# Optimization experiments

Hardware: AMD Instinct MI355X
Metric: run time of the kernel (lower is better)

Reference implementation:

```python
import math
import jax, jax.numpy as jnp
from jax import lax

D_MODEL = 1024
BATCH = 8
SEQ = 2048
DEPTH = 2
DEC_BATCH = 128
DEC_SEQ = 8
PAST_LEN = 16384

N_MIXERS = 2
N_SSM_LAYERS = (DEPTH + 1) // 2
N_POOL_LAYERS = DEPTH // 2
EXPAND = 2
D_INNER = EXPAND * D_MODEL
SSM_HEADDIM = 64
SSM_HEADS = D_INNER // SSM_HEADDIM
SSM_GROUPS = 8
SSM_HEADS_PER_GROUP = SSM_HEADS // SSM_GROUPS
D_STATE = 128
D_CONV = 4
CONV_DIM = D_INNER + 2 * SSM_GROUPS * D_STATE
IN_PROJ_DIM = D_INNER + CONV_DIM + SSM_HEADS
SSD_CHUNK = 128
POOL_WINDOWS = (2, 4, 8, 16)
POOL_GROUPS = len(POOL_WINDOWS)
POOL_GROUP_DIM = D_MODEL // POOL_GROUPS
POOL_BUF = max(POOL_WINDOWS) - 1
N_MEM = 256
XATTN_HEADS = 4
XATTN_HEAD_DIM = D_MODEL // XATTN_HEADS
D_FF = 4 * D_MODEL
EPS = 1e-5


def rmsnorm(x, g):
    xf = x.astype(jnp.float32)
    y = xf * lax.rsqrt(jnp.mean(xf * xf, axis=-1, keepdims=True) + EPS)
    return (y * g.astype(jnp.float32)).astype(x.dtype)


def ssd_scan(xs, dt, a, bm, cm, h0):
    f32 = jnp.float32
    b, L = xs.shape[0], xs.shape[1]
    q = min(SSD_CHUNK, L)
    nc = -(-L // q)
    pad = nc * q - L
    xs, dt, bm, cm = xs.astype(f32), dt.astype(f32), bm.astype(f32), cm.astype(f32)
    if pad:
        pw = lambda t: jnp.pad(t, [(0, 0), (0, pad)] + [(0, 0)] * (t.ndim - 2))
        xs, dt, bm, cm = pw(xs), pw(dt), pw(bm), pw(cm)
    G, R = SSM_GROUPS, SSM_HEADS_PER_GROUP
    x = xs.reshape(b, nc, q, G, R, SSM_HEADDIM)
    d = dt.reshape(b, nc, q, G, R)
    B = bm.reshape(b, nc, q, G, D_STATE)
    C = cm.reshape(b, nc, q, G, D_STATE)
    acs = jnp.cumsum(d * a.astype(f32).reshape(G, R), axis=2)
    causal = jnp.tril(jnp.ones((q, q), dtype=bool))
    seg = acs[:, :, :, None] - acs[:, :, None, :]
    decay = jnp.exp(jnp.where(causal[:, :, None, None], seg, -jnp.inf))
    xdt = x * d[..., None]
    cb = jnp.einsum('bclgn,bcsgn->bclsg', C, B)
    y_diag = jnp.einsum('bclsgr,bcsgrp->bclgrp', cb[..., None] * decay, xdt)
    decay_end = jnp.exp(acs[:, :, -1:] - acs)
    chunk_states = jnp.einsum('bcsgn,bcsgr,bcsgrp->bcgrpn', B, decay_end, xdt)
    chunk_decay = jnp.exp(acs[:, :, -1])

    def step(h, inp):
        st, dec = inp
        return h * dec[..., None, None] + st, h

    h_init = h0.astype(f32).reshape(b, G, R, SSM_HEADDIM, D_STATE)
    h_final, h_prev = lax.scan(step, h_init,
                               (jnp.moveaxis(chunk_states, 1, 0), jnp.moveaxis(chunk_decay, 1, 0)))
    h_prev = jnp.moveaxis(h_prev, 0, 1)
    y_off = jnp.einsum('bclgn,bcgrpn,bclgr->bclgrp', C, h_prev, jnp.exp(acs))
    y = (y_diag + y_off).reshape(b, nc * q, SSM_HEADS, SSM_HEADDIM)[:, :L]
    return y, h_final.reshape(b, SSM_HEADS, SSM_HEADDIM, D_STATE)


def mamba_mixer(u, conv_buf, ssm_state, w_in, conv_w, conv_b, dt_bias, a_log, d_skip, norm_gated, w_out):
    b, L, _ = u.shape
    zxbcdt = u @ w_in
    z = zxbcdt[..., :D_INNER]
    xbc = zxbcdt[..., D_INNER:D_INNER + CONV_DIM]
    dt_raw = zxbcdt[..., D_INNER + CONV_DIM:]
    xpad = jnp.concatenate([conv_buf.astype(xbc.dtype), xbc], axis=1)
    conv = conv_b + sum(xpad[:, k:k + L] * conv_w[k] for k in range(D_CONV))
    xbc_act = jax.nn.silu(conv)
    new_conv = xpad[:, L:]
    xs = xbc_act[..., :D_INNER].reshape(b, L, SSM_HEADS, SSM_HEADDIM)
    bm = xbc_act[..., D_INNER:D_INNER + SSM_GROUPS * D_STATE].reshape(b, L, SSM_GROUPS, D_STATE)
    cm = xbc_act[..., D_INNER + SSM_GROUPS * D_STATE:].reshape(b, L, SSM_GROUPS, D_STATE)
    dt = jax.nn.softplus(dt_raw.astype(jnp.float32) + dt_bias.astype(jnp.float32))
    a = -jnp.exp(a_log.astype(jnp.float32))
    y, new_state = ssd_scan(xs, dt, a, bm, cm, ssm_state)
    y = y + d_skip.astype(jnp.float32)[:, None] * xs.astype(jnp.float32)
    yg = y.reshape(b, L, D_INNER) * jax.nn.silu(z.astype(jnp.float32))
    yg = yg.reshape(b, L, SSM_GROUPS, D_INNER // SSM_GROUPS)
    yg = yg * lax.rsqrt(jnp.mean(yg * yg, axis=-1, keepdims=True) + EPS)
    yg = yg.reshape(b, L, D_INNER) * norm_gated.astype(jnp.float32)
    out = yg.astype(u.dtype) @ w_out
    return out, new_conv, new_state.astype(ssm_state.dtype)


def pool_mixer(u, buf, pos0, w_pool, pool_scale):
    b, L, D = u.shape
    uf = u.astype(jnp.float32)
    ext = jnp.concatenate([buf.astype(jnp.float32), uf], axis=1)
    cs = jnp.concatenate([jnp.zeros((b, 1, D), jnp.float32), jnp.cumsum(ext, axis=1)], axis=1)
    pos = pos0 + jnp.arange(L)
    W = POOL_BUF + 1
    outs = []
    for g, w in enumerate(POOL_WINDOWS):
        sl = slice(g * POOL_GROUP_DIM, (g + 1) * POOL_GROUP_DIM)
        win_sum = cs[:, W:W + L, sl] - cs[:, W - w:W - w + L, sl]
        cnt = jnp.minimum(pos + 1, w).astype(jnp.float32)[None, :, None]
        outs.append(win_sum / cnt)
    pooled = jnp.concatenate(outs, axis=-1) - uf
    mixed = jnp.einsum('blgc,gcd->blgd', pooled.reshape(b, L, POOL_GROUPS, POOL_GROUP_DIM),
                       w_pool.astype(jnp.float32)).reshape(b, L, D)
    out = (mixed * pool_scale.astype(jnp.float32)).astype(u.dtype)
    return out, ext[:, L:].astype(u.dtype)


def mem_kv(mem, g_mem, w_k, w_v):
    b, m, _ = mem.shape
    mn = rmsnorm(mem, g_mem)
    k = (mn @ w_k).reshape(b, m, XATTN_HEADS, XATTN_HEAD_DIM)
    v = (mn @ w_v).reshape(b, m, XATTN_HEADS, XATTN_HEAD_DIM)
    return k, v


def cross_attn(h, k, v, w_q, w_o):
    b, L, _ = h.shape
    q = (h @ w_q).reshape(b, L, XATTN_HEADS, XATTN_HEAD_DIM)
    s = jnp.einsum('blhd,bmhd->bhlm', q.astype(jnp.float32), k.astype(jnp.float32)) * (XATTN_HEAD_DIM ** -0.5)
    p = jax.nn.softmax(s, axis=-1)
    o = jnp.einsum('bhlm,bmhd->blhd', p, v.astype(jnp.float32)).reshape(b, L, D_MODEL)
    return o.astype(h.dtype) @ w_o


def sq_relu_mlp(h, w_up, w_down):
    a = jax.nn.relu(h @ w_up)
    return (a * a) @ w_down


def setup_inputs(seed: int = 0) -> dict:
    key = jax.random.key(seed)
    ks = jax.random.split(key, 32)
    f32 = jnp.float32
    nrm = lambda k, shape, s: jax.random.normal(k, shape, f32) * s
    gain = lambda k, shape: 1.0 + 0.1 * jax.random.normal(k, shape, f32)
    kv_shape = (DEPTH, DEC_BATCH, N_MEM, XATTN_HEADS, XATTN_HEAD_DIM)
    dt0 = jnp.exp(jax.random.uniform(ks[16], (N_SSM_LAYERS, SSM_HEADS), f32, math.log(1e-3), math.log(1e-1)))
    return {
        'x_prompt': nrm(ks[0], (BATCH, SEQ, D_MODEL), 1.0),
        'x_sample': nrm(ks[1], (DEC_BATCH, DEC_SEQ, D_MODEL), 1.0),
        'cache_mem_k': nrm(ks[2], kv_shape, 1.0),
        'cache_mem_v': nrm(ks[3], kv_shape, 1.0),
        'state_ssm': nrm(ks[4], (N_SSM_LAYERS, DEC_BATCH, SSM_HEADS, SSM_HEADDIM, D_STATE), 0.1),
        'state_conv': nrm(ks[5], (N_SSM_LAYERS, DEC_BATCH, D_CONV - 1, CONV_DIM), 1.0),
        'state_pool': nrm(ks[6], (N_POOL_LAYERS, DEC_BATCH, POOL_BUF, D_MODEL), 1.0),
        'mem_prompt': nrm(ks[7], (BATCH, N_MEM, D_MODEL), 1.0),
        'norm_mix': gain(ks[8], (DEPTH, D_MODEL)),
        'norm_xattn': gain(ks[9], (DEPTH, D_MODEL)),
        'norm_mem': gain(ks[10], (DEPTH, D_MODEL)),
        'norm_mlp': gain(ks[11], (DEPTH, D_MODEL)),
        'norm_final': gain(ks[12], (D_MODEL,)),
        'w_in': nrm(ks[13], (N_SSM_LAYERS, D_MODEL, IN_PROJ_DIM), D_MODEL ** -0.5),
        'conv_w': nrm(ks[14], (N_SSM_LAYERS, D_CONV, CONV_DIM), D_CONV ** -0.5),
        'conv_b': nrm(ks[15], (N_SSM_LAYERS, CONV_DIM), 0.01),
        'dt_bias': dt0 + jnp.log(-jnp.expm1(-dt0)),
        'a_log': jnp.log(jax.random.uniform(ks[17], (N_SSM_LAYERS, SSM_HEADS), f32, 1.0, 16.0)),
        'd_skip': gain(ks[18], (N_SSM_LAYERS, SSM_HEADS)),
        'norm_gated': gain(ks[19], (N_SSM_LAYERS, D_INNER)),
        'w_out': nrm(ks[20], (N_SSM_LAYERS, D_INNER, D_MODEL), D_INNER ** -0.5),
        'w_pool': nrm(ks[21], (N_POOL_LAYERS, POOL_GROUPS, POOL_GROUP_DIM, POOL_GROUP_DIM), POOL_GROUP_DIM ** -0.5),
        'pool_scale': gain(ks[22], (N_POOL_LAYERS, D_MODEL)),
        'w_xq': nrm(ks[23], (DEPTH, D_MODEL, D_MODEL), D_MODEL ** -0.5),
        'w_xk': nrm(ks[24], (DEPTH, D_MODEL, D_MODEL), D_MODEL ** -0.5),
        'w_xv': nrm(ks[25], (DEPTH, D_MODEL, D_MODEL), D_MODEL ** -0.5),
        'w_xo': nrm(ks[26], (DEPTH, D_MODEL, D_MODEL), D_MODEL ** -0.5),
        'w_up': nrm(ks[27], (DEPTH, D_MODEL, D_FF), D_MODEL ** -0.5),
        'w_down': nrm(ks[28], (DEPTH, D_FF, D_MODEL), D_FF ** -0.5),
    }


def reference(x_prompt, x_sample, cache_mem_k, cache_mem_v, state_ssm, state_conv, state_pool, mem_prompt,
              norm_mix, norm_xattn, norm_mem, norm_mlp, norm_final,
              w_in, conv_w, conv_b, dt_bias, a_log, d_skip, norm_gated, w_out,
              w_pool, pool_scale, w_xq, w_xk, w_xv, w_xo, w_up, w_down):
    xp, xs = x_prompt, x_sample
    bp = x_prompt.shape[0]
    mk_p, mv_p = [], []
    ssm_p, conv_p, pool_p = [], [], []
    ssm_s, conv_s, pool_s = [], [], []
    for i in range(DEPTH):
        j = i // N_MIXERS
        hp = rmsnorm(xp, norm_mix[i])
        hs = rmsnorm(xs, norm_mix[i])
        if i % N_MIXERS == 0:
            prm = (w_in[j], conv_w[j], conv_b[j], dt_bias[j], a_log[j], d_skip[j], norm_gated[j], w_out[j])
            zc = jnp.zeros((bp, D_CONV - 1, CONV_DIM), x_prompt.dtype)
            zs = jnp.zeros((bp, SSM_HEADS, SSM_HEADDIM, D_STATE), state_ssm.dtype)
            op, cp, sp = mamba_mixer(hp, zc, zs, *prm)
            osm, csm, ssm = mamba_mixer(hs, state_conv[j], state_ssm[j], *prm)
            conv_p.append(cp); ssm_p.append(sp)
            conv_s.append(csm); ssm_s.append(ssm)
        else:
            zb = jnp.zeros((bp, POOL_BUF, D_MODEL), x_prompt.dtype)
            op, pbp = pool_mixer(hp, zb, 0, w_pool[j], pool_scale[j])
            osm, pbs = pool_mixer(hs, state_pool[j], PAST_LEN, w_pool[j], pool_scale[j])
            pool_p.append(pbp); pool_s.append(pbs)
        xp = xp + op
        xs = xs + osm
        k_p, v_p = mem_kv(mem_prompt, norm_mem[i], w_xk[i], w_xv[i])
        mk_p.append(k_p); mv_p.append(v_p)
        xp = xp + cross_attn(rmsnorm(xp, norm_xattn[i]), k_p, v_p, w_xq[i], w_xo[i])
        xs = xs + cross_attn(rmsnorm(xs, norm_xattn[i]), cache_mem_k[i], cache_mem_v[i], w_xq[i], w_xo[i])
        xp = xp + sq_relu_mlp(rmsnorm(xp, norm_mlp[i]), w_up[i], w_down[i])
        xs = xs + sq_relu_mlp(rmsnorm(xs, norm_mlp[i]), w_up[i], w_down[i])
    y_prompt = rmsnorm(xp, norm_final)
    y_sample = rmsnorm(xs, norm_final)
    new_mem_k_p = jnp.stack(mk_p)
    new_mem_v_p = jnp.stack(mv_p)
    new_ssm_p = jnp.stack(ssm_p)
    new_conv_p = jnp.stack(conv_p)
# ... rest of the reference not shown
```

## Files before the change

### kernel.hip

```cpp
#include <hip/hip_runtime.h>
#include <cstdio>
#include <cstdint>
__device__ __forceinline__ int opqv(int v) { asm volatile("" : "+v"(v)); return v; }
template <class P> __device__ __forceinline__ P* opqs(P* p) { asm volatile("" : "+s"(p)); return p; }
namespace pg8 {
#define PG8_LAS __attribute__((address_space(3)))
typedef unsigned short bf16_t;
typedef short bf16x8 __attribute__((ext_vector_type(8)));
typedef float f32x4 __attribute__((ext_vector_type(4)));
typedef unsigned u32x4 __attribute__((ext_vector_type(4)));
constexpr int BM = 256, BK = 64, HALF = 128, HTB = HALF * BK * 2  , STAGE_BYTES = 8 * HTB, NXCD = 8, WGM = 8;

__host__ __device__ __forceinline__ int lds_byte(int r, int c) { const int st = (r >> 4) * 2 + (c >> 5), rr = r & 15, cc = c & 31, ob = rr * 64 + cc * 2; return st * 1024 + (ob ^ (((ob >> 9) & 1) << 5)); }
__host__ __device__ __forceinline__ void stage_rc(int b, int& R, int& C) { const int st = b / 1024, sb = b % 1024, swz = sb ^ (((sb >> 9) & 1) << 5); R = (st >> 1) * 16 + swz / 64; C = (st & 1) * 32 + (swz % 64) / 2; }
__host__ __device__ __forceinline__ int perm32(int rho) { const int n = rho >> 4, i = rho & 15; return 8 * (i >> 2) + 4 * n + (i & 3); }

struct Unit { int pm, pn; };
struct Gemm { const bf16_t* A; const bf16_t* Bt; int M, N, K, lda, apn; };

struct StaticOrder {
    int nM, nN, nwg, G, c;
    __host__ __device__ void init(int M, int N, int G_, int c_) { nM = M / BM; nN = N / BM; nwg = nM * nN; G = G_; c = c_; }
    __host__ __device__ bool next(int i, Unit& u) const {
        const long L = (long)i * G + c; if (L >= nwg) return false;
// ... 180 lines not shown
    bf16_t* ZX; float* DT; LAS const float* tab; mutable int ui;
    __device__ __forceinline__ void operator()(const f32x4 (&acc)[2][2][4][2], const Unit& u, int wr, int wc, int fr, int fq) const {
        const int row0 = u.pm * 256 + wr * 64 + fr;
        const bool last = (u.pn == 24);
        LAS const float* tb = tab + ui * 256 + wr * 64 + fr; ++ui;
        if (last && wc != 0) return;
#pragma unroll
        for (int ai = 0; ai < 2; ++ai)
#pragma unroll
            for (int m = 0; m < 4; ++m) {
                const int row = row0 + ai * 128 + m * 16;
                const float r = tb[ai * 128 + m * 16];
                if (!last) {
                    bf16_t* rowp = ZX + (size_t)row * NZX + u.pn * 256 + wc * 32 + 8 * fq;
#pragma unroll
                    for (int bj = 0; bj < 2; ++bj) {
                        const f32x4 v0 = acc[ai][bj][m][0] * r, v1 = acc[ai][bj][m][1] * r;
                        u32x4 w; w.x = pk(v0[0], v0[1]); w.y = pk(v0[2], v0[3]); w.z = pk(v1[0], v1[1]); w.w = pk(v1[2], v1[3]);
                        *(u32x4*)(rowp + bj * 128) = w;
                    }
                } else {
                    float* dp = DT + (size_t)row * 32 + 8 * fq;
                    *(f32x4*)(dp) = acc[ai][0][m][0] * r; *(f32x4*)(dp + 4) = acc[ai][0][m][1] * r;
                }
                asm volatile("" ::: "memory");
            }
    }
};

template <int ACT> struct EpiScaleBf16 {
    static constexpr bool PERM = true, AFTER_DRAIN = false;
    bf16_t* O; int ldc; LAS const float* tab; mutable int ui;
    __device__ __forceinline__ void operator()(const f32x4 (&acc)[2][2][4][2], const Unit& u, int wr, int wc, int fr, int fq) const {
        const int row0 = u.pm * 256 + wr * 64 + fr;
        LAS const float* tb = tab + ui * 256 + wr * 64 + fr; ++ui;
#pragma unroll
        for (int ai = 0; ai < 2; ++ai)
#pragma unroll
            for (int m = 0; m < 4; ++m) {
                const int row = row0 + ai * 128 + m * 16;
                const float r = tb[ai * 128 + m * 16];
                bf16_t* rowp = O + (size_t)row * ldc + u.pn * 256 + wc * 32 + 8 * fq;
#pragma unroll
                for (int bj = 0; bj < 2; ++bj) {
                    f32x4 v0 = acc[ai][bj][m][0] * r, v1 = acc[ai][bj][m][1] * r;
                    if (ACT == 1) {
#pragma unroll
                        for (int j = 0; j < 4; ++j) { const float a0 = fmaxf(v0[j], 0.f), a1 = fmaxf(v1[j], 0.f); v0[j] = a0 * a0; v1[j] = a1 * a1; }
                    }
                    u32x4 w; w.x = pk(v0[0], v0[1]); w.y = pk(v0[2], v0[3]); w.z = pk(v1[0], v1[1]); w.w = pk(v1[2], v1[3]);
                    *(u32x4*)(rowp + bj * 128) = w;
                }
                asm volatile("" ::: "memory");
            }
    }
};

struct EpiMemKV {
    static constexpr bool PERM = true, AFTER_DRAIN = false;
    float* outK; const float* rstd; int layer; bf16_t* kvb;
    __device__ __forceinline__ void operator()(const f32x4 (&acc)[2][2][4][2], const Unit& u, int wr, int wc, int fr, int fq) const {
        const int row0 = u.pm * 256 + wr * 64 + fr;
        float* base = outK + (size_t)((u.pn >> 2) & 1) * 4194304 + (size_t)layer * (2048 * 1024) + (u.pn & 3) * 256 + wc * 32 + 8 * fq;
#pragma unroll
        for (int ai = 0; ai < 2; ++ai)
#pragma unroll
            for (int m = 0; m < 4; ++m) {
                const int row = row0 + ai * 128 + m * 16;
                const float r = rstd[row];
                float* rowp = base + (size_t)row * 1024;
                bf16_t* rowb = kvb + ((size_t)(layer * 2 + ((u.pn >> 2) & 1)) * 2048 + row) * 1024 + (u.pn & 3) * 256 + wc * 32 + 8 * fq;
#pragma unroll
                for (int bj = 0; bj < 2; ++bj) {
                    const f32x4 v0 = acc[ai][bj][m][0] * r, v1 = acc[ai][bj][m][1] * r;
                    *(f32x4*)(rowp + bj * 128) = v0; *(f32x4*)(rowp + bj * 128 + 4) = v1;
                    u32x4 wv; wv.x = pk(v0[0], v0[1]); wv.y = pk(v0[2], v0[3]); wv.z = pk(v1[0], v1[1]); wv.w = pk(v1[2], v1[3]);
                    *(u32x4*)(rowb + bj * 128) = wv;
                }
                asm volatile("" ::: "memory");
            }
    }
};

struct EpiResid {
    static constexpr bool PERM = false, AFTER_DRAIN = false;
    const float* base_p; const float* base_s; float* X; bf16_t* XB; float* ssq;
    __device__ __forceinline__ void operator()(const f32x4 (&acc)[2][2][4][2], const Unit& u, int wr, int wc, int fr, int fq) const {
        const float* base = base_p + ((u.pm < 64) ? (ptrdiff_t)0 : (base_s - base_p));
        const int row0 = u.pm * 256 + wr * 64 + fr, col0 = u.pn * 256 + wc * 32 + 4 * fq;
        f32x4 nb[2][2];
#pragma unroll
        for (int bj = 0; bj < 2; ++bj)
#pragma unroll
            for (int n = 0; n < 2; ++n) nb[bj][n] = *(const f32x4*)(base + (size_t)row0 * 1024 + col0 + bj * 128 + n * 16);
#pragma unroll
        for (int ai = 0; ai < 2; ++ai)
#pragma unroll
            for (int m = 0; m < 4; ++m) {
                const int row = row0 + ai * 128 + m * 16;
                const size_t off = (size_t)row * 1024 + col0;
                f32x4 cb[2][2];
#pragma unroll
                for (int bj = 0; bj < 2; ++bj)
#pragma unroll
                    for (int n = 0; n < 2; ++n) cb[bj][n] = nb[bj][n];
                if (ai * 4 + m < 7) { const int rn = ai * 4 + m + 1; const size_t offn = (size_t)(row0 + (rn >> 2) * 128 + (rn & 3) * 16) * 1024 + col0;
#pragma unroll
                    for (int bj = 0; bj < 2; ++bj)
#pragma unroll
                        for (int n = 0; n < 2; ++n) nb[bj][n] = *(const f32x4*)(base + offn + bj * 128 + n * 16); }
                float s = 0.f;
#pragma unroll
                for (int bj = 0; bj < 2; ++bj)
#pragma unroll
                    for (int n = 0; n < 2; ++n) {
                        const f32x4 b = cb[bj][n];
                        const f32x4 x = b + acc[ai][bj][m][n];
                        s += (x[0] * x[0] + x[1] * x[1]) + (x[2] * x[2] + x[3] * x[3]);
                        *(f32x4*)(X + off + bj * 128 + n * 16) = x;
                        if (XB) { u32x2 w; w.x = pk(x[0], x[1]); w.y = pk(x[2], x[3]);
                        *(u32x2*)(XB + off + bj * 128 + n * 16) = w; }
                    }
                s += __shfl_xor(s, 16); s += __shfl_xor(s, 32);
                if (fq == 0) ssq[(size_t)row * 16 + u.pn * 4 + wc] = s;
                asm volatile("" ::: "memory");
            }
    }
};

constexpr size_t MiB = 1u << 20;
constexpr size_t WS_CTL = 0, CTL_ZERO_BYTES = 32768;
constexpr size_t WS_WIN = 1 * MiB, WS_WOUT = 14 * MiB, WS_WQ = 18 * MiB, WS_WKV = 22 * MiB, WS_WO = 30 * MiB, WS_WUP = 34 * MiB, WS_WDN = 50 * MiB, WS_WPOOL = 66 * MiB;
constexpr size_t WS_MEMB = 67 * MiB, WS_MEMR = 71 * MiB, WS_SSQ = 72 * MiB, WS_SSQH = 74 * MiB, WS_DT = 77 * MiB;
constexpr size_t WS_XB = 80 * MiB, WS_QB = 114 * MiB, WS_OB = 148 * MiB, WS_YG = 182 * MiB, WS_ZX = 250 * MiB, WS_ACT = 454 * MiB, WS_HB = 590 * MiB, WS_KVB = 726 * MiB, WS_END = 742 * MiB;
constexpr size_t OUT_X = 0, OUT_MK = 17825792, OUT_MV = 22020096, OUT_SSMP = 26214400, OUT_CONVP = 28311552, OUT_POOLP = 28409856, OUT_SSMS = 28532736, OUT_CONVS = 62087168, OUT_POOLS = 63660032, OUT_TOTAL = 65626112;

constexpr int NWAVES = 8, NTHR = 512;
constexpr int RING_BYTES = 131072, LDS_BYTES = 153600 + 256, MISC_OFF = 150 * 1024;
constexpr int CW_BAR = 4096;

#define XB_TMO      128
#define XB_XCNT(j)  (256  + 64 * (j))
#define XB_XSUB(j)  (1280 + 64 * (j))
#define XB_XGEN(j)  (2304 + 64 * (j))
#define XB_TOP      3328
#define XB_TOPGEN   3392
#define XCD_BAR_WORDS 3456
#define XB_SPIN_CAP (1u << 18)
__device__ __forceinline__ unsigned xb_ld(unsigned* p)              { return __hip_atomic_load(p, __ATOMIC_RELAXED, __HIP_MEMORY_SCOPE_AGENT); }
__device__ __forceinline__ unsigned xb_add(unsigned* p, unsigned v) { return __hip_atomic_fetch_add(p, v, __ATOMIC_RELAXED, __HIP_MEMORY_SCOPE_AGENT); }
__device__ __forceinline__ unsigned xb_xcc_id() { return (unsigned)__builtin_amdgcn_s_getreg((3 << 11) | 20) & 0xFu; }
#define XB_SPIN(cond, bar) do { unsigned _sp = 0; while (cond) { __builtin_amdgcn_s_sleep(1); \
    if ((++_sp & 255u) == 0u) { if (xb_ld(&(bar)[XB_TMO])) break; if (_sp > XB_SPIN_CAP) { atomicAdd(&(bar)[XB_TMO], 1u); break; } } } } while (0)
struct XcdBarrier { unsigned* bar; unsigned x; volatile LAS unsigned* st; };
__device__ __forceinline__ XcdBarrier xcd_barrier_post(unsigned* bar, volatile LAS unsigned* st) {
    XcdBarrier b; b.bar = bar; b.x = xb_xcc_id(); b.st = st;
    if (threadIdx.x == 0) (void)xb_add(&bar[XB_XCNT(b.x)], 1u);
    return b;
}
__device__ __forceinline__ void xcd_barrier_complete(unsigned* bar, unsigned x, unsigned& nloc, unsigned& nx) {
    const unsigned G = gridDim.x * gridDim.y * gridDim.z;
    unsigned sum, cnt, mine, sp = 0u;
    for (;;) {
        sum = 0u; cnt = 0u; mine = 0u;
#pragma unroll
        for (unsigned j = 0; j < 16; ++j) { const unsigned c = xb_ld(&bar[XB_XCNT(j)]); sum += c; cnt += (c > 0u) ? 1u : 0u; mine = (j == x) ? c : mine; }
        if (sum == G) break;
        __builtin_amdgcn_s_sleep(1);
        if ((++sp & 255u) == 0u) { if (xb_ld(&bar[XB_TMO])) break; if (sp > XB_SPIN_CAP) { atomicAdd(&bar[XB_TMO], 1u); break; } }
    }
    nloc = mine > 0u ? mine : 1u; nx = cnt > 0u ? cnt : 1u;
}
__device__ __forceinline__ void xcd_barrier(const XcdBarrier& b) {
    asm volatile("s_waitcnt vmcnt(0)" ::: "memory");
    __syncthreads();
    if (threadIdx.x == 0) {
        unsigned* bar = b.bar;
        __builtin_amdgcn_s_waitcnt(0);
        unsigned nloc = b.st[0], nx = b.st[1];
        if (nloc == 0u) { xcd_barrier_complete(bar, b.x, nloc, nx); b.st[0] = nloc; b.st[1] = nx; }
        const unsigned old = xb_add(&bar[XB_XSUB(b.x)], 1u);
        const unsigned gen = old / nloc;
        if (old + 1u == (gen + 1u) * nloc) {
            __builtin_amdgcn_fence(__ATOMIC_RELEASE, "agent");
            asm volatile("s_waitcnt vmcnt(0)" ::: "memory");
            const unsigned og = xb_add(&bar[XB_TOP], 1u);
            const unsigned tg = og / nx;
            if (og + 1u == (tg + 1u) * nx) xb_add(&bar[XB_TOPGEN], 1u);
            else XB_SPIN(xb_ld(&bar[XB_TOPGEN]) == tg, bar);
            __builtin_amdgcn_fence(__ATOMIC_ACQUIRE, "agent");
            xb_add(&bar[XB_XGEN(b.x)], 1u);
            asm volatile("s_waitcnt vmcnt(0)" ::: "memory");
        } else {
            XB_SPIN(xb_ld(&bar[XB_XGEN(b.x)]) == gen, bar);
            __builtin_amdgcn_fence(__ATOMIC_ACQUIRE, "agent");
            asm volatile("s_waitcnt vmcnt(0)" ::: "memory");
        }
    }
    __syncthreads();
}

struct Args { const float* in[29]; float* out; unsigned char* ws; int ph_lo, ph_hi; };
static_assert(sizeof(Args) == 31 * 8 + 8, "no padding in Args");
struct Ctx {
    LAS unsigned char* lds; unsigned char* ws; float* out;
    int tid, lane, wave, G, bid;
};
// ... 423 lines not shown
            for (int kk = 0; kk < 8; ++kk) { u32x4 pw; pw.x = pk(st[2 * kk][0], st[2 * kk][1]); pw.y = pk(st[2 * kk][2], st[2 * kk][3]); pw.z = pk(st[2 * kk + 1][0], st[2 * kk + 1][1]); pw.w = pk(st[2 * kk + 1][2], st[2 * kk + 1][3]);
                pf[rs][kk] = __builtin_bit_cast(bf16x8, pw); }
        }
    }
    __syncthreads();
    if (PROMPT) stage_kv_bf(lds, (const bf16_t*)Vg, VP, tid); else stage_kv(lds, (const float*)Vg, VP, tid);
    __syncthreads();
    if (active) {
#pragma unroll
        for (int rs = 0; rs < NRS; ++rs) {
            const int q = rs * 128 + w * 16 + l16;
#pragma unroll
            for (int dt = 0; dt < 16; ++dt) { f32x4 acc = (f32x4){0.f, 0.f, 0.f, 0.f};
#pragma unroll
                for (int kk = 0; kk < 8; ++kk) { const LAS unsigned char* ap = lds + (unsigned)((32 * kk + 4 * kq + (l16 >> 2)) * VP + (16 * dt + 4 * (l16 & 3)) * 2);
                    const bf16x8 af = cat8(lds_tr(ap), lds_tr(ap + 16 * VP)); acc = MFMA16(af, pf[rs][kk], acc); }
                if (q < nrows) { const float iv = inv[rs]; u32x2 o; o.x = pk(acc[0] * iv, acc[1] * iv); o.y = pk(acc[2] * iv, acc[3] * iv); *(u32x2*)(Og + (size_t)q * 1024 + 16 * dt + 4 * kq) = o; }
                asm volatile("" ::: "memory"); }
        }
    }
    __syncthreads();
}
__device__ __forceinline__ void p_attn(Ctx& C, int layer) {
    const bf16_t* QB = (const bf16_t*)(C.ws + WS_QB); bf16_t* OB = (bf16_t*)(C.ws + WS_OB); const bf16_t* KVB = (const bf16_t*)(C.ws + WS_KVB);
    const int cls = (C.G == 256) ? C.bid % 3 : 0;
    for (int u0 = C.bid, k = 0; u0 < 768; u0 += C.G, ++k) {
        int u = u0; if (C.G == 256) { const int kk = cls == 0 ? k : (cls == 1 ? (k == 0 ? 1 : (k == 1 ? 0 : 2)) : (k + 1) % 3); u = C.bid + 256 * kk; }
        if (u < 256) { const int qt = u & 7, h = (u >> 3) & 3, b = u >> 5;
            const size_t ko = ((size_t)(layer * 2) * 2048 + (size_t)b * 256) * 1024 + h * 256; const size_t qo = (size_t)(b * 2048 + qt * 256) * 1024 + h * 256;
            attn_unit<true>(C, KVB + ko, KVB + ko + (size_t)2048 * 1024, QB + qo, OB + qo);
        } else { const int v = u - 256, h = v & 3, b = v >> 2;
            const size_t kvo = (size_t)layer * 128 * 256 * 1024 + (size_t)b * 256 * 1024 + h * 256; const size_t qo = (size_t)(TP + b * 8) * 1024 + h * 256;
            attn_unit<false>(C, INP(2) + kvo, INP(3) + kvo, QB + qo, OB + qo);
        }
    }
}

constexpr int SG_P = 544, SG_T = 64 * SG_P, SG_RED = 4 * SG_T;
template <int MODE>
__device__ __forceinline__ void sgemm_sample(Ctx& C, const bf16_t* A, int lda, int apn, const bf16_t* Bt, int K, const float* base, float* X, bf16_t* XB, float* ssq, bf16_t* O) {
    LAS unsigned char* lds = C.lds;
    const int ns = K >> 8;
    for (int t = C.bid; t < 256; t += C.G) {
        const int tid = opqv(C.tid), lane = tid & 63, w = C.wave, l16 = lane & 15, kq = lane >> 4, wm = w & 3, wn = w >> 2;
        const int tm = t & 15, tn = t >> 4;
        const bf16_t* Ap = A + (size_t)(TP + 64 * tm) * lda + (tn >> 2) * apn;
        const bf16_t* Bp = Bt + (size_t)(64 * tn) * K;
        u32x4 ra[4], rb[4];
#pragma unroll
        for (int i = 0; i < 4; ++i) { const int id = tid + 512 * i, row = id >> 5, cc = id & 31;
            ra[i] = *(const u32x4*)(Ap + (size_t)row * lda + cc * 8); rb[i] = *(const u32x4*)(Bp + (size_t)row * K + cc * 8); }
        __syncthreads();
#pragma unroll
        for (int i = 0; i < 4; ++i) { const int id = tid + 512 * i, row = id >> 5, cc = id & 31;
            *(LAS u32x4*)(lds + row * SG_P + cc * 16) = ra[i]; *(LAS u32x4*)(lds + SG_T + row * SG_P + cc * 16) = rb[i]; }
        __syncthreads();
        f32x4 acc[2] = {(f32x4){0.f, 0.f, 0.f, 0.f}, (f32x4){0.f, 0.f, 0.f, 0.f}};
#pragma unroll 1
        for (int st = 0; st < ns; ++st) {
            const int buf = st & 1;
            if (st + 1 < ns) {
#pragma unroll
                for (int i = 0; i < 4; ++i) { const int id = tid + 512 * i, row = id >> 5, cc = id & 31;
                    ra[i] = *(const u32x4*)(Ap + (size_t)row * lda + (st + 1) * 256 + cc * 8); rb[i] = *(const u32x4*)(Bp + (size_t)row * K + (st + 1) * 256 + cc * 8); }
            }
            const LAS unsigned char* ab = lds + buf * 2 * SG_T + (16 * wm + l16) * SG_P + kq * 16;
            const LAS unsigned char* bb = lds + buf * 2 * SG_T + SG_T + (32 * wn + l16) * SG_P + kq * 16;
#pragma unroll
            for (int ks = 0; ks < 8; ++ks) { const bf16x8 af = *(LAS bf16x8*)(ab + ks * 64);
                const bf16x8 b0 = *(LAS bf16x8*)(bb + ks * 64), b1 = *(LAS bf16x8*)(bb + 16 * SG_P + ks * 64);
                acc[0] = MFMA16(b0, af, acc[0]); acc[1] = MFMA16(b1, af, acc[1]); }
            if (st + 1 < ns) {
#pragma unroll
                for (int i = 0; i < 4; ++i) { const int id = tid + 512 * i, row = id >> 5, cc = id & 31;
                    *(LAS u32x4*)(lds + (buf ^ 1) * 2 * SG_T + row * SG_P + cc * 16) = ra[i]; *(LAS u32x4*)(lds + (buf ^ 1) * 2 * SG_T + SG_T + row * SG_P + cc * 16) = rb[i]; }
            }
            __syncthreads();
        }
        const int row = TP + 64 * tm + 16 * wm + l16, col0 = 64 * tn + 32 * wn + 4 * kq;
        if (MODE == 0) {
            float sq = 0.f;
#pragma unroll
            for (int j = 0; j < 2; ++j) { const size_t off = (size_t)row * 1024 + col0 + 16 * j;
                const f32x4 x = *(const f32x4*)(base + off) + acc[j];
                sq += (x[0] * x[0] + x[1] * x[1]) + (x[2] * x[2] + x[3] * x[3]);
                *(f32x4*)(X + off) = x; if (XB) { u32x2 o; o.x = pk(x[0], x[1]); o.y = pk(x[2], x[3]); *(u32x2*)(XB + off) = o; } }
            sq += __shfl_xor(sq, 16); sq += __shfl_xor(sq, 32);
            LAS float* red = (LAS float*)(lds + SG_RED);
            if (wn == 1 && kq == 0) red[16 * wm + l16] = sq;
            __syncthreads();
            if (wn == 0 && kq == 0) ssq[(size_t)row * 16 + tn] = sq + red[16 * wm + l16];
        } else {
            const float r = row_rstd(ssq, row);
#pragma unroll
            for (int j = 0; j < 2; ++j) { const f32x4 v = acc[j] * r; u32x2 o; o.x = pk(v[0], v[1]); o.y = pk(v[2], v[3]); *(u32x2*)(O + (size_t)row * 1024 + col0 + 16 * j) = o; }
        }
    }
    __syncthreads();
}

template <int W> __device__ __forceinline__ void pool_run(Ctx& C, bool sample, int b, int t0, int nrows, LAS const float* rs) {
    const int c0 = C.tid * 2;
    const float* X = C.out + OUT_X; bf16_t* PO = (bf16_t*)(C.ws + WS_OB);
    const f32x2 gm = *(const f32x2*)(INP(8) + 1024 + c0); const float* spool_ = INP(6);
    const int mbase = sample ? TP + b * 8 : b * 2048 + t0;
    f32x2 ring[16]; f32x2 S = (f32x2){0.f, 0.f};
#pragma unroll
    for (int k = 0; k < 16; ++k) ring[k] = (f32x2){0.f, 0.f};
    const int nblk = (nrows + 16 + 15) / 16;
    for (int blk = 0; blk < nblk; ++blk) {
#pragma unroll
        for (int k = 0; k < 16; ++k) {
            const int r = blk * 16 + k - 16;
            if (r < nrows) {
                f32x2 u = (f32x2){0.f, 0.f};
                if (r >= 0) { const f32x2 xv = *(const f32x2*)(X + (size_t)(mbase + r) * 1024 + c0); const float rr = rs[r + 16]; u = xv * rr * gm; }
                else if (sample) { if (r >= -15) u = *(const f32x2*)(spool_ + (size_t)(b * 15 + r + 15) * 1024 + c0); }
                else if (t0 > 0 && r >= -15) { const f32x2 xv = *(const f32x2*)(X + (size_t)(mbase + r) * 1024 + c0); const float rr = rs[r + 16]; u = xv * rr * gm; }
                S = S + u - ring[(k + 16 - W) & 15];
                ring[k] = u;
                if (r >= 0) {
                    const int pos = sample ? TP + r : t0 + r;
                    const float cnt = (float)((pos + 1) < W ? (pos + 1) : W);
                    const f32x2 pl = S * (1.0f / cnt) - u;
                    *(unsigned*)(PO + (size_t)(mbase + r) * 1024 + c0) = pk(pl[0], pl[1]);
                    if (sample) *(f32x2*)(C.out + OUT_POOLS + (size_t)(b * 15 + 7 + r) * 1024 + c0) = u;
                    else if (t0 + r >= 2033) *(f32x2*)(C.out + OUT_POOLP + (size_t)(b * 15 + (t0 + r - 2033)) * 1024 + c0) = u;
                }
            }
        }
    }
}
__device__ __forceinline__ void p_pool_elem(Ctx& C) {
    LAS float* rs = (LAS float*)C.lds;
    const float* ssq = (const float*)(C.ws + WS_SSQ);
    for (int u = C.bid; u < 256 + 128; u += C.G) {
        const bool sample = u >= 256;
        const int b = sample ? u - 256 : u >> 5, t0 = sample ? 0 : (u & 31) * 64, nrows = sample ? 8 : 64;
        const int mbase = sample ? TP + b * 8 : b * 2048 + t0;
        __syncthreads();
        if (C.tid < 80) { const int r = C.tid - 16; float v = 0.f; if (r < nrows && (r >= 0 || (!sample && t0 > 0))) v = row_rstd(ssq, mbase + r); rs[C.tid] = v; }
        __syncthreads();
        const int grp = C.tid >> 7;
        if (grp == 0) pool_run<2>(C, sample, b, t0, nrows, rs); else if (grp == 1) pool_run<4>(C, sample, b, t0, nrows, rs);
        else if (grp == 2) pool_run<8>(C, sample, b, t0, nrows, rs); else pool_run<16>(C, sample, b, t0, nrows, rs);
        if (sample) {
            const float* spool_ = INP(6);
            for (int i = C.tid; i < 7 * 256; i += NTHR) { const int j = i >> 8, c4 = (i & 255) * 4;
                *(f32x4*)(C.out + OUT_POOLS + (size_t)(b * 15 + j) * 1024 + c4) = *(const f32x4*)(spool_ + (size_t)(b * 15 + 8 + j) * 1024 + c4); }
        }
    }
}

__device__ __forceinline__ void p_final(Ctx& C) {
    float* X = C.out + OUT_X; const float* ssq = (const float*)(C.ws + WS_SSQ); const float* gf = INP(12);
    const int gw = C.bid * NWAVES + C.wave, NGW = C.G * NWAVES;
    const f32x4* gp = (const f32x4*)gf + C.lane;
    f32x4 gv[4];
#pragma unroll
    for (int j = 0; j < 4; ++j) gv[j] = gp[64 * j];
    for (int m0 = gw; m0 < T; m0 += 2 * NGW) {
        const int m1 = (m0 + NGW < T) ? m0 + NGW : m0;
        f32x4* x0 = (f32x4*)(X + (size_t)m0 * 1024) + C.lane; f32x4* x1 = (f32x4*)(X + (size_t)m1 * 1024) + C.lane;
        f32x4 a[4], b[4];
#pragma unroll
        for (int j = 0; j < 4; ++j) { a[j] = x0[64 * j]; b[j] = x1[64 * j]; }
        const float r0 = row_rstd(ssq, m0), r1 = row_rstd(ssq, m1);
#pragma unroll
        for (int j = 0; j < 4; ++j) x0[64 * j] = a[j] * r0 * gv[j];
        if (m1 != m0) {
#pragma unroll
            for (int j = 0; j < 4; ++j) x1[64 * j] = b[j] * r1 * gv[j];
        }
    }
}

constexpr int N_PHASES = 19;
#ifndef MK_MULTI
#define MK_MULTI 0
#endif
typedef pg8::StaticOrder SO;
__global__ void __launch_bounds__(NTHR, 2) fwd_kernel(Args args) {
    extern __shared__ __attribute__((aligned(16))) unsigned char lds_raw[];
    Ctx C; C.lds = (LAS unsigned char*)lds_raw; C.ws = args.ws; C.out = args.out;
    C.tid = threadIdx.x; C.lane = C.tid & 63; C.wave = __builtin_amdgcn_readfirstlane(C.tid >> 6); C.G = gridDim.x; C.bid = blockIdx.x;
    volatile LAS unsigned* MISC = (volatile LAS unsigned*)(C.lds + MISC_OFF);
    if (C.tid < 16) MISC[C.tid] = 0u;
    __syncthreads();
    const int lo = args.ph_lo, hi = args.ph_hi;
    XcdBarrier bar; bar.bar = (unsigned*)(C.ws + WS_CTL) + CW_BAR; bar.x = 0; bar.st = MISC;
    if (hi - lo > 1) bar = xcd_barrier_post((unsigned*)(C.ws + WS_CTL) + CW_BAR, MISC);
#ifndef PH_MASK
#define PH_MASK 0x7ffff
#endif
#define IN(k) (((PH_MASK >> (k)) & 1) && lo <= (k) && (k) < hi)
#ifndef REP_PHASE
#define REP_PHASE -1
#endif
#define REPN(k) for (int rep_ = 0; rep_ < ((k) == REP_PHASE ? 2 : 1); ++rep_)
#define SEAM(k) do { if (IN(k) && IN((k) + 1)) xcd_barrier(bar); } while (0)
    LAS unsigned char* ring = C.lds;
#define PHP unsigned char* ws = opqs(args.ws); float* OUTP = opqs(args.out); bf16_t* XB = (bf16_t*)(ws + WS_XB); float* SSQ = (float*)(ws + WS_SSQ); float* X = OUTP + OUT_X; (void)XB; (void)SSQ; (void)X;

    if (IN(0)) REPN(0) { p_prologue(C); } SEAM(0);
    if (IN(1)) REPN(1) {
        PHP
        pg8::Gemm g{XB, (const bf16_t*)(ws + WS_WIN), T, NINP, 1024, 1024, 0}; SO S; S.init(T, NINP, C.G, C.bid);
        fill_rstd_table(ring, S, SSQ);
        EpiInProj E{(bf16_t*)(ws + WS_ZX), (float*)(ws + WS_DT), (LAS const float*)(ring + RSTD_TAB_OFF), 0};
        pg8::gemm_phase<EpiInProj, SO, true, true>(ring, g, S, E);
        {
            pg8::Gemm g2{(const bf16_t*)(ws + WS_MEMB), (const bf16_t*)(ws + WS_WKV), 2048, 2048, 1024, 1024, 0}; SO S2; S2.init(2048, 2048, C.G, (C.bid + C.G - 192) % C.G);
            EpiMemKV E2{OUTP + OUT_MK, (const float*)(ws + WS_MEMR), 0, (bf16_t*)(ws + WS_KVB)};
            pg8::gemm_phase<EpiMemKV, SO, true, true>(ring, g2, S2, E2);
        }
        if (C.G == 256 && C.bid >= 164 && C.bid < 192) convert_weights<2>(C, (C.bid - 164) * NWAVES + C.wave, 28 * NWAVES);
        else if (C.G != 256) convert_weights<2>(C, C.bid * NWAVES + C.wave, C.G * NWAVES);
    } SEAM(1);
    if (IN(2)) REPN(2) { p_conv(C); } SEAM(2);
    if (IN(3)) REPN(3) { p_ssd(C); } SEAM(3);
    if (IN(4)) { p_gnorm(C); } SEAM(4);
    if (IN(5)) {
        PHP
        pg8::Gemm g{(const bf16_t*)(ws + WS_YG), (const bf16_t*)(ws + WS_WOUT), TP, 1024, 2048, 2048, 0}; SO S; S.init(TP, 1024, C.G, C.bid);
        const float* xs_ = INP(1) - (size_t)TP * 1024;
        EpiResid E{INP(0), xs_, X, XB, SSQ};
        pg8::gemm_phase<EpiResid, SO, true, true>(ring, g, S, E);
        sgemm_sample<0>(C, g.A, 2048, 0, g.Bt, 2048, xs_, X, XB, SSQ, nullptr);
    } SEAM(5);
#pragma unroll 1
    for (int ly = 0; ly < 2; ++ly) {
        const int pb = ly == 0 ? 6 : 13;
        if (ly == 1) {
            if (IN(11)) { p_pool_elem(C); } SEAM(11);
            if (IN(12)) {
                PHP
                pg8::Gemm g{(const bf16_t*)(ws + WS_OB), (const bf16_t*)(ws + WS_WPOOL), TP, 1024, 256, 1024, 256}; SO S; S.init(TP, 1024, C.G, C.bid);
                EpiResid E{X, X, X, XB, SSQ};
                pg8::gemm_phase<EpiResid, SO, true, true>(ring, g, S, E);
                sgemm_sample<0>(C, g.A, 1024, 256, g.Bt, 256, X, X, XB, SSQ, nullptr);
            } SEAM(12);
        }
        if (IN(pb)) {
            PHP
            pg8::Gemm g{XB, (const bf16_t*)(ws + WS_WQ) + (size_t)ly * 1048576, TP, 1024, 1024, 1024, 0}; SO S; S.init(TP, 1024, C.G, C.bid);
            fill_rstd_table(ring, S, SSQ);
            EpiScaleBf16<0> E{(bf16_t*)(ws + WS_QB), 1024, (LAS const float*)(ring + RSTD_TAB_OFF), 0};
            pg8::gemm_phase<EpiScaleBf16<0>, SO, true, true>(ring, g, S, E);
            sgemm_sample<1>(C, g.A, 1024, 0, g.Bt, 1024, nullptr, nullptr, nullptr, SSQ, (bf16_t*)(ws + WS_QB));
        } SEAM(pb);
        if (IN(pb + 1)) REPN(pb + 1) { p_attn(C, ly); } SEAM(pb + 1);
        if (IN(pb + 2)) {
            PHP
            pg8::Gemm g{(const bf16_t*)(ws + WS_OB), (const bf16_t*)(ws + WS_WO) + (size_t)ly * 1048576, TP, 1024, 1024, 1024, 0}; SO S; S.init(TP, 1024, C.G, C.bid);
            EpiResid E{X, X, X, XB, SSQ};
            pg8::gemm_phase<EpiResid, SO, true, true>(ring, g, S, E);
            sgemm_sample<0>(C, g.A, 1024, 0, g.Bt, 1024, X, X, XB, SSQ, nullptr);
        } SEAM(pb + 2);
        if (IN(pb + 3)) REPN(pb + 3) {
            PHP
            pg8::Gemm g{XB, (const bf16_t*)(ws + WS_WUP) + (size_t)ly * 4194304, T, 4096, 1024, 1024, 0}; SO S; S.init(T, 4096, C.G, C.bid);
            fill_rstd_table(ring, S, SSQ);
            EpiScaleBf16<1> E{(bf16_t*)(ws + WS_HB), 4096, (LAS const float*)(ring + RSTD_TAB_OFF), 0};
            pg8::gemm_phase<EpiScaleBf16<1>, SO, true, true>(ring, g, S, E);
            if (ly == 0) {
                pg8::Gemm g2{(const bf16_t*)(ws + WS_MEMB), (const bf16_t*)(ws + WS_WKV) + (size_t)2048 * 1024, 2048, 2048, 1024, 1024, 0}; SO S2; S2.init(2048, 2048, C.G, (C.bid + C.G - 64) % C.G);
                EpiMemKV E2{OUTP + OUT_MK, (const float*)(ws + WS_MEMR), 1, (bf16_t*)(ws + WS_KVB)};
                pg8::gemm_phase<EpiMemKV, SO, true, true>(ring, g2, S2, E2);
                const int half = C.G / 2;
                if (C.bid >= half) convert_weights<1>(C, (C.bid - half) * NWAVES + C.wave, (C.G - half) * NWAVES);
            }
        } SEAM(pb + 3);
        if (IN(pb + 4)) {
            PHP
            pg8::Gemm g{(const bf16_t*)(ws + WS_HB), (const bf16_t*)(ws + WS_WDN) + (size_t)ly * 4194304, TP, 1024, 4096, 4096, 0}; SO S; S.init(TP, 1024, C.G, C.bid);
            bf16_t* XBo = (ly == 0) ? XB : (bf16_t*)nullptr;
            EpiResid E{X, X, X, XBo, SSQ};
            pg8::gemm_phase<EpiResid, SO, true, true>(ring, g, S, E);
            sgemm_sample<0>(C, g.A, 4096, 0, g.Bt, 4096, X, X, XBo, SSQ, nullptr);
        } SEAM(pb + 4);
    }
    if (IN(18)) { p_final(C); }
#undef IN
#undef SEAM
}

extern "C" void kernel_launch(void* const* d_in, const int* in_sizes, int n_in, void* d_out, int out_size, void* d_ws, size_t ws_size, hipStream_t stream) {
    static int grid = 0;
    if (grid == 0) {
        if (n_in != 29 || out_size != (int)OUT_TOTAL || ws_size < WS_END) { fprintf(stderr, "kernel_launch: unexpected shapes: n_in %d out %d ws %zu\n", n_in, out_size, ws_size); grid = -1; return; }
        int dev = 0, cus = 0, per_cu = 0;
        if (hipGetDevice(&dev) != hipSuccess || hipDeviceGetAttribute(&cus, hipDeviceAttributeMultiprocessorCount, dev) != hipSuccess) { grid = -1; return; }
        if (hipFuncSetAttribute((const void*)fwd_kernel, hipFuncAttributeMaxDynamicSharedMemorySize, LDS_BYTES) != hipSuccess) { fprintf(stderr, "kernel_launch: hipFuncSetAttribute failed\n"); grid = -1; return; }
        if (hipOccupancyMaxActiveBlocksPerMultiprocessor(&per_cu, (const void*)fwd_kernel, NTHR, LDS_BYTES) != hipSuccess || per_cu < 1) { fprintf(stderr, "kernel_launch: occupancy query says %d\n", per_cu); }
        (void)hipGetLastError();
        grid = cus;
    }
    if (grid < 0) return;
    (void)hipMemsetAsync((char*)d_ws + WS_CTL, 0, CTL_ZERO_BYTES, stream);
    Args a{};
    for (int i = 0; i < 29; ++i) a.in[i] = (const float*)d_in[i];
    a.out = (float*)d_out; a.ws = (unsigned char*)d_ws;
#if MK_MULTI
    for (int p = 0; p < N_PHASES; ++p) { a.ph_lo = p; a.ph_hi = p + 1; hipLaunchKernelGGL(fwd_kernel, dim3(grid), dim3(NTHR), LDS_BYTES, stream, a); }
#else
    a.ph_lo = 0; a.ph_hi = N_PHASES;
    hipLaunchKernelGGL(fwd_kernel, dim3(grid), dim3(NTHR), LDS_BYTES, stream, a);
#endif
}
```

Baseline: 1.835 ms.

## Keep residual stream only in bf16, dropping the fp32 residual copy

The residual stream is now stored only as bf16 in the XB workspace. The separate fp32 copy in the output buffer is no longer written. Residual epilogues, the pooling mixer and the final RMSNorm read the bf16 residual and widen it, and only the final normalised output is written as fp32. This removes the fp32 residual read and write traffic in every residual GEMM epilogue. In exchange, the residual is rounded to bf16 at every layer, which adds accumulated rounding error and may push accuracy toward the tolerance limit.

```diff
diff --git a/kernel.hip b/kernel.hip
--- a/kernel.hip
+++ b/kernel.hip
@@ -286,17 +286,21 @@
     }
 };
 
-struct EpiResid {
+template <bool BASE_F32> struct EpiResidT {
     static constexpr bool PERM = false, AFTER_DRAIN = false;
-    const float* base_p; const float* base_s; float* X; bf16_t* XB; float* ssq;
+    const float* base_p; const float* base_s; bf16_t* XB; float* ssq;
+    __device__ __forceinline__ f32x4 ldb(const float* bf, size_t off) const {
+        if constexpr (BASE_F32) return *(const f32x4*)(bf + off);
+        else { const u32x2 v = *(const u32x2*)(XB + off); return (f32x4){bflo(v.x), bfhi(v.x), bflo(v.y), bfhi(v.y)}; }
+    }
     __device__ __forceinline__ void operator()(const f32x4 (&acc)[2][2][4][2], const Unit& u, int wr, int wc, int fr, int fq) const {
-        const float* base = base_p + ((u.pm < 64) ? (ptrdiff_t)0 : (base_s - base_p));
+        const float* bf = BASE_F32 ? base_p + ((u.pm < 64) ? (ptrdiff_t)0 : (base_s - base_p)) : (const float*)nullptr;
         const int row0 = u.pm * 256 + wr * 64 + fr, col0 = u.pn * 256 + wc * 32 + 4 * fq;
         f32x4 nb[2][2];
 #pragma unroll
         for (int bj = 0; bj < 2; ++bj)
 #pragma unroll
-            for (int n = 0; n < 2; ++n) nb[bj][n] = *(const f32x4*)(base + (size_t)row0 * 1024 + col0 + bj * 128 + n * 16);
+            for (int n = 0; n < 2; ++n) nb[bj][n] = ldb(bf, (size_t)row0 * 1024 + col0 + bj * 128 + n * 16);
 #pragma unroll
         for (int ai = 0; ai < 2; ++ai)
 #pragma unroll
@@ -312,21 +316,19 @@
 #pragma unroll
                     for (int bj = 0; bj < 2; ++bj)
 #pragma unroll
-                        for (int n = 0; n < 2; ++n) nb[bj][n] = *(const f32x4*)(base + offn + bj * 128 + n * 16); }
-                float s = 0.f;
+                        for (int n = 0; n < 2; ++n) nb[bj][n] = ldb(bf, offn + bj * 128 + n * 16); }
+                float sq = 0.f;
 #pragma unroll
                 for (int bj = 0; bj < 2; ++bj)
 #pragma unroll
                     for (int n = 0; n < 2; ++n) {
-                        const f32x4 b = cb[bj][n];
-                        const f32x4 x = b + acc[ai][bj][m][n];
-                        s += (x[0] * x[0] + x[1] * x[1]) + (x[2] * x[2] + x[3] * x[3]);
-                        *(f32x4*)(X + off + bj * 128 + n * 16) = x;
-                        if (XB) { u32x2 w; w.x = pk(x[0], x[1]); w.y = pk(x[2], x[3]);
-                        *(u32x2*)(XB + off + bj * 128 + n * 16) = w; }
+                        const f32x4 x = cb[bj][n] + acc[ai][bj][m][n];
+                        sq += (x[0] * x[0] + x[1] * x[1]) + (x[2] * x[2] + x[3] * x[3]);
+                        u32x2 w; w.x = pk(x[0], x[1]); w.y = pk(x[2], x[3]);
+                        *(u32x2*)(XB + off + bj * 128 + n * 16) = w;
                     }
-                s += __shfl_xor(s, 16); s += __shfl_xor(s, 32);
-                if (fq == 0) ssq[(size_t)row * 16 + u.pn * 4 + wc] = s;
+                sq += __shfl_xor(sq, 16); sq += __shfl_xor(sq, 32);
+                if (fq == 0) ssq[(size_t)row * 16 + u.pn * 4 + wc] = sq;
                 asm volatile("" ::: "memory");
             }
     }
@@ -916,9 +918,10 @@
             float sq = 0.f;
 #pragma unroll
             for (int j = 0; j < 2; ++j) { const size_t off = (size_t)row * 1024 + col0 + 16 * j;
-                const f32x4 x = *(const f32x4*)(base + off) + acc[j];
+                f32x4 bv; if (base) bv = *(const f32x4*)(base + off); else { const u32x2 v = *(const u32x2*)(XB + off); bv = (f32x4){bflo(v.x), bfhi(v.x), bflo(v.y), bfhi(v.y)}; }
+                const f32x4 x = bv + acc[j];
                 sq += (x[0] * x[0] + x[1] * x[1]) + (x[2] * x[2] + x[3] * x[3]);
-                *(f32x4*)(X + off) = x; if (XB) { u32x2 o; o.x = pk(x[0], x[1]); o.y = pk(x[2], x[3]); *(u32x2*)(XB + off) = o; } }
+                u32x2 o; o.x = pk(x[0], x[1]); o.y = pk(x[2], x[3]); *(u32x2*)(XB + off) = o; }
             sq += __shfl_xor(sq, 16); sq += __shfl_xor(sq, 32);
             LAS float* red = (LAS float*)(lds + SG_RED);
             if (wn == 1 && kq == 0) red[16 * wm + l16] = sq;
@@ -935,7 +938,7 @@
 
 template <int W> __device__ __forceinline__ void pool_run(Ctx& C, bool sample, int b, int t0, int nrows, LAS const float* rs) {
     const int c0 = C.tid * 2;
-    const float* X = C.out + OUT_X; bf16_t* PO = (bf16_t*)(C.ws + WS_OB);
+    const bf16_t* XS = (const bf16_t*)(C.ws + WS_XB); bf16_t* PO = (bf16_t*)(C.ws + WS_OB);
     const f32x2 gm = *(const f32x2*)(INP(8) + 1024 + c0); const float* spool_ = INP(6);
     const int mbase = sample ? TP + b * 8 : b * 2048 + t0;
     f32x2 ring[16]; f32x2 S = (f32x2){0.f, 0.f};
@@ -948,9 +951,9 @@
             const int r = blk * 16 + k - 16;
             if (r < nrows) {
                 f32x2 u = (f32x2){0.f, 0.f};
-                if (r >= 0) { const f32x2 xv = *(const f32x2*)(X + (size_t)(mbase + r) * 1024 + c0); const float rr = rs[r + 16]; u = xv * rr * gm; }
+                if (r >= 0) { const unsigned xr = *(const unsigned*)(XS + (size_t)(mbase + r) * 1024 + c0); const f32x2 xv = (f32x2){bflo(xr), bfhi(xr)}; const float rr = rs[r + 16]; u = xv * rr * gm; }
                 else if (sample) { if (r >= -15) u = *(const f32x2*)(spool_ + (size_t)(b * 15 + r + 15) * 1024 + c0); }
-                else if (t0 > 0 && r >= -15) { const f32x2 xv = *(const f32x2*)(X + (size_t)(mbase + r) * 1024 + c0); const float rr = rs[r + 16]; u = xv * rr * gm; }
+                else if (t0 > 0 && r >= -15) { const unsigned xr = *(const unsigned*)(XS + (size_t)(mbase + r) * 1024 + c0); const f32x2 xv = (f32x2){bflo(xr), bfhi(xr)}; const float rr = rs[r + 16]; u = xv * rr * gm; }
                 S = S + u - ring[(k + 16 - W) & 15];
                 ring[k] = u;
                 if (r >= 0) {
@@ -987,7 +990,7 @@
 }
 
 __device__ __forceinline__ void p_final(Ctx& C) {
-    float* X = C.out + OUT_X; const float* ssq = (const float*)(C.ws + WS_SSQ); const float* gf = INP(12);
+    float* Y = C.out + OUT_X; const bf16_t* XS = (const bf16_t*)(C.ws + WS_XB); const float* ssq = (const float*)(C.ws + WS_SSQ); const float* gf = INP(12);
     const int gw = C.bid * NWAVES + C.wave, NGW = C.G * NWAVES;
     const f32x4* gp = (const f32x4*)gf + C.lane;
     f32x4 gv[4];
@@ -995,16 +998,17 @@
     for (int j = 0; j < 4; ++j) gv[j] = gp[64 * j];
     for (int m0 = gw; m0 < T; m0 += 2 * NGW) {
         const int m1 = (m0 + NGW < T) ? m0 + NGW : m0;
-        f32x4* x0 = (f32x4*)(X + (size_t)m0 * 1024) + C.lane; f32x4* x1 = (f32x4*)(X + (size_t)m1 * 1024) + C.lane;
-        f32x4 a[4], b[4];
+        const u32x2* x0 = (const u32x2*)(XS + (size_t)m0 * 1024) + C.lane; const u32x2* x1 = (const u32x2*)(XS + (size_t)m1 * 1024) + C.lane;
+        u32x2 a[4], b[4];
 #pragma unroll
         for (int j = 0; j < 4; ++j) { a[j] = x0[64 * j]; b[j] = x1[64 * j]; }
         const float r0 = row_rstd(ssq, m0), r1 = row_rstd(ssq, m1);
-#pragma unroll
-        for (int j = 0; j < 4; ++j) x0[64 * j] = a[j] * r0 * gv[j];
+        f32x4* y0 = (f32x4*)(Y + (size_t)m0 * 1024) + C.lane; f32x4* y1 = (f32x4*)(Y + (size_t)m1 * 1024) + C.lane;
+#pragma unroll
+        for (int j = 0; j < 4; ++j) y0[64 * j] = (f32x4){bflo(a[j].x), bfhi(a[j].x), bflo(a[j].y), bfhi(a[j].y)} * r0 * gv[j];
         if (m1 != m0) {
 #pragma unroll
-            for (int j = 0; j < 4; ++j) x1[64 * j] = b[j] * r1 * gv[j];
+            for (int j = 0; j < 4; ++j) y1[64 * j] = (f32x4){bflo(b[j].x), bfhi(b[j].x), bflo(b[j].y), bfhi(b[j].y)} * r1 * gv[j];
         }
     }
 }
@@ -1058,9 +1062,9 @@
         PHP
         pg8::Gemm g{(const bf16_t*)(ws + WS_YG), (const bf16_t*)(ws + WS_WOUT), TP, 1024, 2048, 2048, 0}; SO S; S.init(TP, 1024, C.G, C.bid);
         const float* xs_ = INP(1) - (size_t)TP * 1024;
-        EpiResid E{INP(0), xs_, X, XB, SSQ};
-        pg8::gemm_phase<EpiResid, SO, true, true>(ring, g, S, E);
-        sgemm_sample<0>(C, g.A, 2048, 0, g.Bt, 2048, xs_, X, XB, SSQ, nullptr);
+        EpiResidT<true> E{INP(0), xs_, XB, SSQ};
+        pg8::gemm_phase<EpiResidT<true>, SO, true, true>(ring, g, S, E);
+        sgemm_sample<0>(C, g.A, 2048, 0, g.Bt, 2048, xs_, nullptr, XB, SSQ, nullptr);
     } SEAM(5);
 #pragma unroll 1
     for (int ly = 0; ly < 2; ++ly) {
@@ -1070,9 +1074,9 @@
             if (IN(12)) {
                 PHP
                 pg8::Gemm g{(const bf16_t*)(ws + WS_OB), (const bf16_t*)(ws + WS_WPOOL), TP, 1024, 256, 1024, 256}; SO S; S.init(TP, 1024, C.G, C.bid);
-                EpiResid E{X, X, X, XB, SSQ};
-                pg8::gemm_phase<EpiResid, SO, true, true>(ring, g, S, E);
-                sgemm_sample<0>(C, g.A, 1024, 256, g.Bt, 256, X, X, XB, SSQ, nullptr);
+                EpiResidT<false> E{nullptr, nullptr, XB, SSQ};
+                pg8::gemm_phase<EpiResidT<false>, SO, true, true>(ring, g, S, E);
+                sgemm_sample<0>(C, g.A, 1024, 256, g.Bt, 256, nullptr, nullptr, XB, SSQ, nullptr);
             } SEAM(12);
         }
         if (IN(pb)) {
@@ -1087,9 +1091,9 @@
         if (IN(pb + 2)) {
             PHP
             pg8::Gemm g{(const bf16_t*)(ws + WS_OB), (const bf16_t*)(ws + WS_WO) + (size_t)ly * 1048576, TP, 1024, 1024, 1024, 0}; SO S; S.init(TP, 1024, C.G, C.bid);
-            EpiResid E{X, X, X, XB, SSQ};
-            pg8::gemm_phase<EpiResid, SO, true, true>(ring, g, S, E);
-            sgemm_sample<0>(C, g.A, 1024, 0, g.Bt, 1024, X, X, XB, SSQ, nullptr);
+            EpiResidT<false> E{nullptr, nullptr, XB, SSQ};
+            pg8::gemm_phase<EpiResidT<false>, SO, true, true>(ring, g, S, E);
+            sgemm_sample<0>(C, g.A, 1024, 0, g.Bt, 1024, nullptr, nullptr, XB, SSQ, nullptr);
         } SEAM(pb + 2);
         if (IN(pb + 3)) REPN(pb + 3) {
             PHP
@@ -1108,10 +1112,9 @@
         if (IN(pb + 4)) {
             PHP
             pg8::Gemm g{(const bf16_t*)(ws + WS_HB), (const bf16_t*)(ws + WS_WDN) + (size_t)ly * 4194304, TP, 1024, 4096, 4096, 0}; SO S; S.init(TP, 1024, C.G, C.bid);
-            bf16_t* XBo = (ly == 0) ? XB : (bf16_t*)nullptr;
-            EpiResid E{X, X, X, XBo, SSQ};
-            pg8::gemm_phase<EpiResid, SO, true, true>(ring, g, S, E);
-            sgemm_sample<0>(C, g.A, 4096, 0, g.Bt, 4096, X, X, XBo, SSQ, nullptr);
+            EpiResidT<false> E{nullptr, nullptr, XB, SSQ};
+            pg8::gemm_phase<EpiResidT<false>, SO, true, true>(ring, g, S, E);
+            sgemm_sample<0>(C, g.A, 4096, 0, g.Bt, 4096, nullptr, nullptr, XB, SSQ, nullptr);
         } SEAM(pb + 4);
     }
     if (IN(18)) { p_final(C); }
```

Measured after the change: 1.724 ms. 1.06x faster.
